# Performance work log

Hardware: AMD Instinct MI355X
Metric: run time of the kernel (lower is better)

Reference implementation:

```python
import functools
import jax, jax.numpy as jnp
from jax import lax

D_MODEL = 1024
BATCH = 4
SEQ = 4096
DEPTH = 1
DEC_BATCH = 128
DEC_SEQ = 4
PAST_LEN = 8192

MIX_WIDTH = D_MODEL
HEAD_DIM = 64
RWKV_WIDTH = MIX_WIDTH // 2
RWKV_HEADS = RWKV_WIDTH // HEAD_DIM
ATTN_WIDTH = MIX_WIDTH - RWKV_WIDTH
ATTN_HEADS = ATTN_WIDTH // HEAD_DIM
KV_HEADS = 2
GROUP = ATTN_HEADS // KV_HEADS
DECAY_LORA = 64
AAA_LORA = 64
GATE_LORA = 128
N_RW_COLS = 3 * RWKV_WIDTH + DECAY_LORA + AAA_LORA + GATE_LORA
N_IN_COLS = N_RW_COLS + ATTN_WIDTH + 2 * KV_HEADS * HEAD_DIM
LNX_EPS = 64e-5
WINDOW = 128
ATT_BLOCK = 128
ATTN_SCALE = HEAD_DIM ** -0.5
ROPE_THETA = 500000.0
ROT_DIM = HEAD_DIM // 4
N_META = 16
N_KEYS = 128
N_EXPERTS = N_KEYS * N_KEYS
PEER_HEADS = 8
PEER_TOPK = 16
D_KEY = 256
D_HALF = D_KEY // 2
PEER_BLOCK = 256
NORM_EPS = 1e-5
NEG_INF = -1e30
F32 = jnp.float32


def rmsnorm(x, g):
    xf = x.astype(F32)
    y = xf * lax.rsqrt(jnp.mean(xf * xf, axis=-1, keepdims=True) + NORM_EPS)
    return (y * g.astype(F32)).astype(x.dtype)


def rope_partial(x, pos):
    half = ROT_DIM // 2
    inv_freq = ROPE_THETA ** (-jnp.arange(0, ROT_DIM, 2, dtype=F32) / ROT_DIM)
    ang = pos.astype(F32)[:, None] * inv_freq[None, :]
    cos = jnp.cos(ang)[None, :, None, :]
    sin = jnp.sin(ang)[None, :, None, :]
    xr = x[..., :ROT_DIM].astype(F32)
    x1, x2 = xr[..., :half], xr[..., half:]
    rot = jnp.concatenate([x1 * cos - x2 * sin, x2 * cos + x1 * sin], axis=-1).astype(x.dtype)
    return jnp.concatenate([rot, x[..., ROT_DIM:]], axis=-1)


def sink_probs(scores, mask, sinks):
    s = jnp.where(mask, scores, NEG_INF)
    sk = sinks.astype(F32)[:, :, None, None]
    m = jnp.maximum(jnp.max(s, axis=-1, keepdims=True), sk)
    p = jnp.exp(s - m)
    return p / (jnp.sum(p, axis=-1, keepdims=True) + jnp.exp(sk - m))


def attend_banded(q, k, v, sinks):
    B, L = q.shape[:2]
    front = (-L) % ATT_BLOCK
    n_blk = (L + front) // ATT_BLOCK
    padw = ((0, 0), (front, 0), (0, 0), (0, 0))
    qb = jnp.pad(q, padw).reshape(B, n_blk, ATT_BLOCK, KV_HEADS, GROUP, HEAD_DIM)
    kb = jnp.pad(k, padw).reshape(B, n_blk, ATT_BLOCK, KV_HEADS, HEAD_DIM)
    vb = jnp.pad(v, padw).reshape(B, n_blk, ATT_BLOCK, KV_HEADS, HEAD_DIM)
    prev = lambda t: jnp.pad(t, ((0, 0), (1, 0), (0, 0), (0, 0), (0, 0)))[:, :-1]
    keys = jnp.concatenate([prev(kb), kb], axis=2)
    vals = jnp.concatenate([prev(vb), vb], axis=2)
    qpos = (jnp.arange(L + front) - front).reshape(n_blk, ATT_BLOCK)
    kpos = jnp.concatenate([qpos - ATT_BLOCK, qpos], axis=1)
    dlt = qpos[:, :, None] - kpos[:, None, :]
    mask = (kpos[:, None, :] >= 0) & (dlt >= 0) & (dlt < WINDOW)
    scores = jnp.einsum('bnqkgd,bnskd->bnkgqs', qb, keys).astype(F32) * ATTN_SCALE
    p = sink_probs(scores, mask[None, :, None, None], sinks.reshape(KV_HEADS, GROUP))
    out = jnp.einsum('bnkgqs,bnskd->bnqkgd', p.astype(v.dtype), vals)
    out = out.reshape(B, L + front, ATTN_WIDTH)[:, front:]
    keep = min(WINDOW, L)
    return out, k[:, L - keep:], v[:, L - keep:]


def attend_window(q, k, v, sinks, k_buf, v_buf):
    B, S = q.shape[:2]
    wb = k_buf.shape[1]
    keys = jnp.concatenate([k_buf.astype(k.dtype), k], axis=1)
    vals = jnp.concatenate([v_buf.astype(v.dtype), v], axis=1)
    qpos = PAST_LEN + jnp.arange(S)
    kpos = jnp.concatenate([PAST_LEN - wb + jnp.arange(wb), qpos])
    dlt = qpos[:, None] - kpos[None, :]
    mask = (dlt >= 0) & (dlt < WINDOW)
    qg = q.reshape(B, S, KV_HEADS, GROUP, HEAD_DIM)
    scores = jnp.einsum('bqkgd,bskd->bkgqs', qg, keys).astype(F32) * ATTN_SCALE
    p = sink_probs(scores, mask, sinks.reshape(KV_HEADS, GROUP))
    out = jnp.einsum('bkgqs,bskd->bqkgd', p.astype(v.dtype), vals).reshape(B, S, ATTN_WIDTH)
    return out, keys[:, -wb:], vals[:, -wb:]


def wkv7_scan(r, decay, k, v, a_vec, b_vec, s0):
    def step(S, inp):
        r_t, w_t, k_t, v_t, a_t, b_t = inp
        sa = jnp.einsum('bhij,bhj->bhi', S, a_t)
        S = S * w_t[:, :, None, :] + sa[..., :, None] * b_t[:, :, None, :] + v_t[..., :, None] * k_t[:, :, None, :]
        y = jnp.einsum('bhij,bhj->bhi', S, r_t)
        return S, y
    xs = tuple(jnp.moveaxis(t, 1, 0) for t in (r, decay, k, v, a_vec, b_vec))
    S, ys = lax.scan(step, s0, xs)
    return jnp.moveaxis(ys, 0, 1), S


def rwkv7_time_mix(p, p_prev_row, s0, lp):
    B, T, _ = p.shape
    p_prev = jnp.concatenate([p_prev_row[:, None, :].astype(p.dtype), p[:, :-1]], axis=1)
    m = (p + (p_prev - p) * lp['mu_shift']).astype(F32)
    c = RWKV_WIDTH
    cuts = [c, 2 * c, 3 * c, 3 * c + DECAY_LORA, 3 * c + DECAY_LORA + AAA_LORA]
    xr, xk, xv, xw, xa, xg = jnp.split(m, cuts, axis=-1)
    w = -jax.nn.softplus(-(lp['w0'] + jnp.tanh(xw) @ lp['w_lora_w2'])) - 0.5
    decay = jnp.exp(-jnp.exp(w))
    a = jax.nn.sigmoid(lp['a0'] + xa @ lp['w_lora_a2'])
    g = jax.nn.sigmoid(xg) @ lp['w_lora_g2']
    heads = lambda t: t.reshape(B, T, RWKV_HEADS, HEAD_DIM)
    kk = heads(xk * lp['k_k'])
    kk = kk / jnp.maximum(jnp.sqrt(jnp.sum(kk * kk, axis=-1, keepdims=True)), 1e-12)
    kmod = xk * (1.0 + (a - 1.0) * lp['k_a'])
    r_h, k_h, v_h, a_h = heads(xr), heads(kmod), heads(xv), heads(a)
    y, S = wkv7_scan(r_h, heads(decay), k_h, v_h, -kk, kk * a_h, s0.astype(F32))
    mean = jnp.mean(y, axis=-1, keepdims=True)
    var = jnp.mean(jnp.square(y - mean), axis=-1, keepdims=True)
    y = ((y - mean) * lax.rsqrt(var + LNX_EPS)).reshape(B, T, RWKV_WIDTH) * lp['lnx_w'] + lp['lnx_b']
    y = y + (jnp.sum(r_h * k_h * lp['r_k'], axis=-1, keepdims=True) * v_h).reshape(B, T, RWKV_WIDTH)
    y = y * g
    return y.astype(p.dtype), S


def peer(h, lp):
    shp = h.shape
    t = h.reshape(-1, D_MODEL)
    n = t.shape[0]
    n_blk = -(-n // PEER_BLOCK)
    blocks = jnp.pad(t, ((0, n_blk * PEER_BLOCK - n), (0, 0))).reshape(n_blk, PEER_BLOCK, D_MODEL)
    w_query, sub_keys, eu, ev = lp['w_query'], lp['sub_keys'], lp['expert_u'], lp['expert_v']

    def block(hb):
        q = (hb @ w_query).reshape(PEER_BLOCK, PEER_HEADS, 2, D_HALF).astype(F32)
        s = jnp.einsum('thcd,cnd->thcn', q, sub_keys.astype(F32))
        s1, i1 = lax.top_k(s[:, :, 0], PEER_TOPK)
        s2, i2 = lax.top_k(s[:, :, 1], PEER_TOPK)
        cand = (s1[..., :, None] + s2[..., None, :]).reshape(PEER_BLOCK, PEER_HEADS, PEER_TOPK * PEER_TOPK)
        cidx = (i1[..., :, None] * N_KEYS + i2[..., None, :]).reshape(PEER_BLOCK, PEER_HEADS, PEER_TOPK * PEER_TOPK)
        top, sel = lax.top_k(cand, PEER_TOPK)
        idx = jnp.take_along_axis(cidx, sel, axis=-1).reshape(PEER_BLOCK, PEER_HEADS * PEER_TOPK)
        gate = jax.nn.softmax(top, axis=-1).reshape(PEER_BLOCK, PEER_HEADS * PEER_TOPK)
        pre = jnp.einsum('td,tkd->tk', hb, eu[idx]).astype(F32)
        act = jax.nn.gelu(pre, approximate=False) * gate
        return jnp.einsum('tk,tkd->td', act.astype(hb.dtype), ev[idx])

    out = lax.map(block, blocks).reshape(-1, D_MODEL)[:n]
    return out.reshape(shp)


def trunk_layer(x, pos, prev_h, s0, attend, lp):
    B, T = x.shape[:2]
    h = rmsnorm(x, lp['norm1_g'])
    proj = h @ lp['w_in']
    prev_proj = prev_h.astype(h.dtype) @ lp['w_in'][:, :N_RW_COLS]
    y_rw, s_new = rwkv7_time_mix(proj[..., :N_RW_COLS], prev_proj, s0, lp)
    o = N_RW_COLS
    q = proj[..., o:o + ATTN_WIDTH].reshape(B, T, ATTN_HEADS, HEAD_DIM)
    o += ATTN_WIDTH
    k = proj[..., o:o + KV_HEADS * HEAD_DIM].reshape(B, T, KV_HEADS, HEAD_DIM)
    o += KV_HEADS * HEAD_DIM
    v = proj[..., o:o + KV_HEADS * HEAD_DIM].reshape(B, T, KV_HEADS, HEAD_DIM)
    q = rope_partial(q, pos)
    k = rope_partial(k, pos)
    y_at, k_keep, v_keep = attend(q, k, v, lp['attn_sinks'])
    x = x + jnp.concatenate([y_rw, y_at], axis=-1) @ lp['w_out']
    x = x + peer(rmsnorm(x, lp['norm2_g']), lp)
    return x, (k_keep, v_keep, s_new, h[:, -1])


def setup_inputs(seed: int = 0) -> dict:
    key = jax.random.key(seed)
    ks = jax.random.split(key, 28)
    nrm = lambda k, shp, sc: jax.random.normal(k, shp, F32) * sc
    wb = min(WINDOW, PAST_LEN)
    return {
        'x_prompt': nrm(ks[0], (BATCH, SEQ, D_MODEL), 1.0),
        'x_sample': nrm(ks[1], (DEC_BATCH, DEC_SEQ, D_MODEL), 1.0),
        'cache_k_win': nrm(ks[2], (DEPTH, DEC_BATCH, wb, KV_HEADS, HEAD_DIM), 1.0),
        'cache_v_win': nrm(ks[3], (DEPTH, DEC_BATCH, wb, KV_HEADS, HEAD_DIM), 1.0),
        'state_wkv': nrm(ks[4], (DEPTH, DEC_BATCH, RWKV_HEADS, HEAD_DIM, HEAD_DIM), 0.1),
        'state_shift': nrm(ks[5], (DEPTH, DEC_BATCH, D_MODEL), 1.0),
        'meta_tokens': nrm(ks[6], (N_META, D_MODEL), 1.0),
        'norm1_g': 1.0 + nrm(ks[7], (DEPTH, D_MODEL), 0.02),
        'w_in': nrm(ks[8], (DEPTH, D_MODEL, N_IN_COLS), D_MODEL ** -0.5),
        'mu_shift': jax.random.uniform(ks[9], (DEPTH, N_RW_COLS), F32),
        'w0': jax.random.uniform(ks[10], (DEPTH, RWKV_WIDTH), F32, -6.0, -1.0),
        'w_lora_w2': nrm(ks[11], (DEPTH, DECAY_LORA, RWKV_WIDTH), 0.1),
        'a0': nrm(ks[12], (DEPTH, RWKV_WIDTH), 0.1),
        'w_lora_a2': nrm(ks[13], (DEPTH, AAA_LORA, RWKV_WIDTH), 0.1),
        'w_lora_g2': nrm(ks[14], (DEPTH, GATE_LORA, RWKV_WIDTH), GATE_LORA ** -0.5),
        'k_k': 0.85 + nrm(ks[15], (DEPTH, RWKV_WIDTH), 0.02),
        'k_a': 1.0 + nrm(ks[16], (DEPTH, RWKV_WIDTH), 0.02),
        'r_k': nrm(ks[17], (DEPTH, RWKV_HEADS, HEAD_DIM), 0.1),
        'lnx_w': 1.0 + nrm(ks[18], (DEPTH, RWKV_WIDTH), 0.02),
        'lnx_b': nrm(ks[19], (DEPTH, RWKV_WIDTH), 0.02),
        'attn_sinks': nrm(ks[20], (DEPTH, ATTN_HEADS), 0.5),
        'w_out': nrm(ks[21], (DEPTH, MIX_WIDTH, D_MODEL), MIX_WIDTH ** -0.5),
        'norm2_g': 1.0 + nrm(ks[22], (DEPTH, D_MODEL), 0.02),
# ... rest of the reference not shown
```

## Files before the change

kernel.hip:

```cpp
#include <hip/hip_runtime.h>
#include <hip/hip_cooperative_groups.h>
#include <cstdio>
#include <cstdint>
namespace cg = cooperative_groups;

typedef unsigned short u16;
using bf16x8 = __attribute__((ext_vector_type(8))) short;
using f32x4 = __attribute__((ext_vector_type(4))) float;
using half2v = __attribute__((ext_vector_type(2))) _Float16;

#ifndef MULTI_LAUNCH
#define MULTI_LAUNCH 0
#endif

constexpr int D = 1024, NIN = 2560;
constexpr int LP = 4112, NB = 4, TP = NB * LP;
constexpr int SB = 128, TS = 512;
constexpr int TTOK = TP + TS;
constexpr int PREV0 = TTOK;
constexpr int MROWS = 17152;
constexpr int TPAD = 17024;
constexpr int NOUT = 16896;
constexpr int PAST = 8192;
constexpr int NPH = 11;

constexpr size_t O_YP = 0;
constexpr size_t O_KWP = 17301504, O_VWP = 17367040, O_WKVP = 17432576, O_SHP = 17563648;
constexpr size_t O_KWS = 17567744, O_VWS = 19664896, O_WKVS = 21762048, O_SHS = 25956352;

constexpr size_t WS_WIN = 0;
constexpr size_t WS_WOUT = WS_WIN + 2560ull * 1024 * 2;
constexpr size_t WS_WQ = WS_WOUT + 1024ull * 1024 * 2;
constexpr size_t WS_SUBK = WS_WQ + 2048ull * 1024 * 2;
constexpr size_t WS_W2W = WS_SUBK + 2ull * 128 * 128 * 2;
constexpr size_t WS_W2A = WS_W2W + 512ull * 64 * 2;
constexpr size_t WS_W2G = WS_W2A + 512ull * 64 * 2;
constexpr size_t WS_B = WS_W2G + 512ull * 128 * 2;
constexpr size_t WS_C = WS_B + (size_t)MROWS * 1024 * 2;
constexpr size_t WS_D = WS_C + (size_t)MROWS * NIN * 2;
constexpr size_t WS_E = WS_D + (size_t)TPAD * 512 * 8;
constexpr size_t WS_END = WS_E + (size_t)TPAD * 512 * 4;
constexpr size_t WS_DEC = WS_D, WS_A = WS_D + (size_t)TPAD * 512 * 4, WS_G = WS_A + (size_t)TPAD * 512 * 2;
constexpr size_t WS_EU = WS_D, WS_EV = WS_D + 16384ull * 1024 * 2;
constexpr size_t WS_Q = WS_C, WS_IDX = WS_C + (size_t)NOUT * 2048 * 2, WS_GATE = WS_IDX + (size_t)NOUT * 128 * 4;
static_assert(WS_EV + 16384ull * 1024 * 2 <= WS_E, "expert tables overflow region D");
static_assert(WS_GATE + (size_t)NOUT * 128 * 4 <= WS_D, "idx/gate overflow region C");
static_assert(WS_END <= 256ull * 1024 * 1024, "workspace too large");

constexpr int SMEM_BYTES = 36864;

struct Params {
  const float *x_prompt, *x_sample, *cache_k, *cache_v, *state_wkv, *state_shift, *meta, *norm1_g, *w_in, *mu, *w0,
      *w2w, *a0, *w2a, *w2g, *k_k, *k_a, *r_k, *lnx_w, *lnx_b, *sinks, *w_out, *norm2_g, *w_query, *sub_keys, *eu,
      *ev, *final_g;
  float* out;
  char* ws;
};

__constant__ double INVF[8] = {1.0, 0.19392274474868576, 0.03760603093086393, 0.007292664737217109,
                               0.001414213562373095, 0.0002742481756762073, 5.318295896944988e-05,
                               1.031338537721246e-05};

__device__ __forceinline__ u16 f2bf(float f) {
  unsigned u = __float_as_uint(f);
  u += 0x7fffu + ((u >> 16) & 1u);
  return (u16)(u >> 16);
}
__device__ __forceinline__ float bf2f(u16 h) { return __uint_as_float(((unsigned)h) << 16); }
__device__ __forceinline__ float bflo(unsigned u) { return __uint_as_float(u << 16); }
__device__ __forceinline__ float bfhi(unsigned u) { return __uint_as_float(u & 0xffff0000u); }
__device__ __forceinline__ unsigned pack2bf(float a, float b) { return (unsigned)f2bf(a) | ((unsigned)f2bf(b) << 16); }
__device__ __forceinline__ u16 f2h(float f) {
  _Float16 h = (_Float16)f;
  return __builtin_bit_cast(u16, h);
}

template <int CTRL>
__device__ __forceinline__ float dppf(float x) {
  return __int_as_float(__builtin_amdgcn_update_dpp(0, __float_as_int(x), CTRL, 0xF, 0xF, false));
}
__device__ __forceinline__ float red4(float x) {
  x += dppf<0xB1>(x);
  x += dppf<0x4E>(x);
  return x;
}
__device__ __forceinline__ float red8(float x) {
  x = red4(x);
  x += dppf<0x141>(x);
  return x;
}
__device__ __forceinline__ float red16(float x) {
  x = red8(x);
  x += dppf<0x140>(x);
  return x;
}
__device__ __forceinline__ float redmax16(float x) {
  x = fmaxf(x, dppf<0xB1>(x));
  x = fmaxf(x, dppf<0x4E>(x));
  x = fmaxf(x, dppf<0x141>(x));
  x = fmaxf(x, dppf<0x140>(x));
  return x;
}
__device__ __forceinline__ float rdlane(float x, int l) {
  return __int_as_float(__builtin_amdgcn_readlane(__float_as_int(x), l));
}
__device__ __forceinline__ float wave_sum(float x) {
  x = red16(x);
  return rdlane(x, 0) + rdlane(x, 16) + rdlane(x, 32) + rdlane(x, 48);
}
__device__ __forceinline__ f32x4 mfma16(bf16x8 a, bf16x8 b, f32x4 c) {
  return __builtin_amdgcn_mfma_f32_16x16x32_bf16(a, b, c, 0, 0, 0);
}
__device__ __forceinline__ float sigmoidf_(float x) { return 1.f / (1.f + __expf(-x)); }

template <class Epi>
__device__ __forceinline__ void gemm_tile(const u16* __restrict__ A, int lda, const u16* __restrict__ Bt, int ldb, int K,
                                          char* smem, Epi epi) {
  const int tid = threadIdx.x, wid = tid >> 6, lane = tid & 63, wr = wid >> 1, wc = wid & 1, fr = lane & 15,
            fq = lane >> 4;
  u16* SA = (u16*)smem;
  u16* SB = SA + 128 * 32;
  f32x4 acc[4][4];
#pragma unroll
  for (int m = 0; m < 4; ++m)
#pragma unroll
    for (int n = 0; n < 4; ++n) acc[m][n] = f32x4{0.f, 0.f, 0.f, 0.f};
  const int nk = K / 32;
  for (int kt = 0; kt < nk; ++kt) {
#pragma unroll
    for (int i = 0; i < 2; ++i) {
      int b = tid * 16 + i * 4096, r = b / 64, c = (b % 64) / 2;
      __builtin_amdgcn_global_load_lds((const unsigned*)(A + (size_t)r * lda + kt * 32 + c),
                                       (__attribute__((address_space(3))) unsigned*)((char*)SA + b), 16, 0, 0);
      __builtin_amdgcn_global_load_lds((const unsigned*)(Bt + (size_t)r * ldb + kt * 32 + c),
                                       (__attribute__((address_space(3))) unsigned*)((char*)SB + b), 16, 0, 0);
    }
    asm volatile("s_waitcnt vmcnt(0)" ::: "memory");
    __syncthreads();
    bf16x8 At[4], Bl[4];
#pragma unroll
    for (int m = 0; m < 4; ++m) At[m] = *(const bf16x8*)((const char*)SA + (wr * 64 + m * 16 + fr) * 64 + fq * 16);
#pragma unroll
    for (int n = 0; n < 4; ++n) Bl[n] = *(const bf16x8*)((const char*)SB + (wc * 64 + n * 16 + fr) * 64 + fq * 16);
#pragma unroll
    for (int m = 0; m < 4; ++m)
#pragma unroll
      for (int n = 0; n < 4; ++n) acc[m][n] = mfma16(At[m], Bl[n], acc[m][n]);
    __syncthreads();
  }
#pragma unroll
  for (int m = 0; m < 4; ++m)
#pragma unroll
    for (int n = 0; n < 4; ++n)
#pragma unroll
      for (int j = 0; j < 4; ++j) epi(wr * 64 + m * 16 + fq * 4 + j, wc * 64 + n * 16 + fr, acc[m][n][j]);
}

__device__ void transpose_task(const float* __restrict__ src, int K, int N, u16* __restrict__ dst, int tile, char* smem) {
  const int tid = threadIdx.x;
  int tn = N / 64;
  int k0 = (tile / tn) * 64, n0 = (tile % tn) * 64;
  float* t = (float*)smem;
#pragma unroll 4
  for (int it = 0; it < 16; ++it) {
    int k = it * 4 + (tid >> 6), n = tid & 63;
    t[n * 65 + k] = src[(size_t)(k0 + k) * N + n0 + n];
  }
  __syncthreads();
#pragma unroll 4
  for (int it = 0; it < 16; ++it) {
    int n = it * 4 + (tid >> 6), k = tid & 63;
    dst[(size_t)(n0 + n) * K + k0 + k] = f2bf(t[n * 65 + k]);
  }
  __syncthreads();
}

__device__ void norm1_task(const Params& p, int task) {
  const int wave = threadIdx.x >> 6, lane = threadIdx.x & 63;
  int row = task * 4 + wave;
  u16* h = (u16*)(p.ws + WS_B) + (size_t)row * D;
  const float* src = nullptr;
  bool donorm = true;
  float* shout = nullptr;
  if (row < TP) {
    int b = row / LP, t = row % LP;
    src = (t < 16) ? p.meta + (size_t)t * D : p.x_prompt + ((size_t)b * 4096 + (t - 16)) * D;
    if (t == LP - 1) shout = p.out + O_SHP + (size_t)b * D;
  } else if (row < TTOK) {
    int r = row - TP;
    src = p.x_sample + (size_t)r * D;
    if ((r & 3) == 3) shout = p.out + O_SHS + (size_t)(r >> 2) * D;
  } else if (row < TTOK + SB) {
    src = p.state_shift + (size_t)(row - TTOK) * D;
    donorm = false;
  }
  if (!src) {
#pragma unroll
    for (int i = 0; i < 4; ++i) *(uint2*)(h + (i * 64 + lane) * 4) = uint2{0u, 0u};
// ... 437 lines not shown
  {
    int qr = tid >> 4, l = tid & 15, g = qr >> 2;
    float sink = p.sinks[kvh * 4 + g];
    float mx = -1e30f;
    for (int kj = l; kj < 132; kj += 16) mx = fmaxf(mx, Sc[qr * 136 + kj]);
    mx = redmax16(mx);
    mx = fmaxf(mx, sink);
    float sum = 0.f;
    for (int kj = l; kj < 132; kj += 16) {
      float s = Sc[qr * 136 + kj];
      float e = (s > -1e29f) ? __expf(s - mx) : 0.f;
      Sc[qr * 136 + kj] = e;
      sum += e;
    }
    sum = red16(sum) + __expf(sink - mx);
    float inv = 1.f / sum;
    for (int kj = l; kj < 132; kj += 16) Sc[qr * 136 + kj] *= inv;
  }
  __syncthreads();
  {
    int qr = tid >> 4, d4 = (tid & 15) * 4, g = qr >> 2, s = qr & 3;
    float4 o = {0.f, 0.f, 0.f, 0.f};
    for (int kj = 0; kj < 128; ++kj) {
      float pw = Sc[qr * 136 + kj];
      float4 v = *(const float4*)(p.cache_v + (((size_t)b * 128 + kj) * 2 + kvh) * 64 + d4);
      o.x += pw * v.x; o.y += pw * v.y; o.z += pw * v.z; o.w += pw * v.w;
    }
    for (int kj = 128; kj < 132; ++kj) {
      float pw = Sc[qr * 136 + kj];
      uint2 v = *(const uint2*)(proj + (size_t)(TP + b * 4 + kj - 128) * NIN + 2432 + kvh * 64 + d4);
      o.x += pw * bflo(v.x); o.y += pw * bfhi(v.x); o.z += pw * bflo(v.y); o.w += pw * bfhi(v.y);
    }
    *(uint2*)(mix + (size_t)(TP + b * 4 + s) * 1024 + 512 + (kvh * 4 + g) * 64 + d4) =
        uint2{pack2bf(o.x, o.y), pack2bf(o.z, o.w)};
  }
  __syncthreads();
}

__device__ void phase4(const Params& p, char* smem) {
  constexpr int N_PS = 128, N_SS = 4096, N_AP = NB * 65 * 8, N_AS = 256;
  int first, stride;
  if (gridDim.x >= 2 * N_PS) {
    if ((int)blockIdx.x < N_PS) {
      int t = blockIdx.x;
      int seq = t >> 2, rg = t & 3, b = seq >> 3, h = seq & 7;
      scan_task(p, smem, b * LP, LP, -1, h, rg, nullptr, p.out + O_WKVP + (size_t)seq * 4096);
      return;
    }
    first = N_PS + (blockIdx.x - N_PS);
    stride = gridDim.x - N_PS;
  } else {
    first = blockIdx.x;
    stride = gridDim.x;
  }
  for (int task = first; task < N_PS + N_SS + N_AP + N_AS; task += stride) {
    int t = task;
    if (t < N_PS) {
      int seq = t >> 2, rg = t & 3, b = seq >> 3, h = seq & 7;
      scan_task(p, smem, b * LP, LP, -1, h, rg, nullptr, p.out + O_WKVP + (size_t)seq * 4096);
      continue;
    }
    t -= N_PS;
    if (t < N_SS) {
      int seq = t >> 2, rg = t & 3, b = seq >> 3, h = seq & 7;
      scan_task(p, smem, TP + b * 4, 4, PREV0 + b, h, rg, p.state_wkv + (size_t)seq * 4096,
                p.out + O_WKVS + (size_t)seq * 4096);
      continue;
    }
    t -= N_SS;
    if (t < N_AP) { attn_prompt_task(p, smem, t); continue; }
    t -= N_AP;
    attn_sample_task(p, smem, t);
  }
}

__device__ void post_task(const Params& p, int task) {
  const int wave = threadIdx.x >> 6, lane = threadIdx.x & 63;
  int row = task * 4 + wave;
  if (row >= TTOK) return;
  const u16* proj = (const u16*)(p.ws + WS_C);
  const float* yraw = (const float*)(p.ws + WS_E);
  const u16* ab = (const u16*)(p.ws + WS_A);
  const u16* gb = (const u16*)(p.ws + WS_G);
  u16* mix = (u16*)(p.ws + WS_B);
  int prow;
  if (row < TP) { int t = row % LP; prow = t > 0 ? row - 1 : -1; }
  else { int r = row - TP; prow = (r & 3) ? row - 1 : PREV0 + (r >> 2); }
  int c0 = lane * 8;
  float y[8];
  {
    float4 a = *(const float4*)(yraw + (size_t)row * 512 + c0), bq = *(const float4*)(yraw + (size_t)row * 512 + c0 + 4);
    y[0] = a.x; y[1] = a.y; y[2] = a.z; y[3] = a.w; y[4] = bq.x; y[5] = bq.y; y[6] = bq.z; y[7] = bq.w;
  }
  float s = 0.f;
#pragma unroll
  for (int e = 0; e < 8; ++e) s += y[e];
  float mean = red8(s) * (1.f / 64.f);
  float vs = 0.f;
#pragma unroll
  for (int e = 0; e < 8; ++e) { float d = y[e] - mean; vs += d * d; }
  float rstd = rsqrtf(red8(vs) * (1.f / 64.f) + 64e-5f);
  float xr[8], xk[8], xv[8];
  auto ld8 = [&](int coff, float* o) {
    uint4 a = *(const uint4*)(proj + (size_t)row * NIN + coff + c0);
    uint4 q = prow >= 0 ? *(const uint4*)(proj + (size_t)prow * NIN + coff + c0) : uint4{0, 0, 0, 0};
    unsigned ua[4] = {a.x, a.y, a.z, a.w}, uq[4] = {q.x, q.y, q.z, q.w};
#pragma unroll
    for (int e = 0; e < 4; ++e) {
      float x0 = bflo(ua[e]), x1 = bfhi(ua[e]), p0 = bflo(uq[e]), p1 = bfhi(uq[e]);
      float m0 = p.mu[coff + c0 + 2 * e], m1 = p.mu[coff + c0 + 2 * e + 1];
      o[2 * e] = x0 + (p0 - x0) * m0;
      o[2 * e + 1] = x1 + (p1 - x1) * m1;
    }
  };
  ld8(0, xr);
  ld8(512, xk);
  ld8(1024, xv);
  float aa[8], gg[8];
  {
    uint4 a = *(const uint4*)(ab + (size_t)row * 512 + c0), g = *(const uint4*)(gb + (size_t)row * 512 + c0);
    unsigned ua[4] = {a.x, a.y, a.z, a.w}, ug[4] = {g.x, g.y, g.z, g.w};
#pragma unroll
    for (int e = 0; e < 4; ++e) {
      aa[2 * e] = bflo(ua[e]); aa[2 * e + 1] = bfhi(ua[e]);
      gg[2 * e] = bflo(ug[e]); gg[2 * e + 1] = bfhi(ug[e]);
    }
  }
  float bs = 0.f;
#pragma unroll
  for (int e = 0; e < 8; ++e) {
    float km = xk[e] * (1.f + (aa[e] - 1.f) * p.k_a[c0 + e]);
    bs += xr[e] * km * p.r_k[c0 + e];
  }
  bs = red8(bs);
  unsigned o[4];
#pragma unroll
  for (int e = 0; e < 4; ++e) {
    float v0 = ((y[2 * e] - mean) * rstd * p.lnx_w[c0 + 2 * e] + p.lnx_b[c0 + 2 * e] + bs * xv[2 * e]) * gg[2 * e];
    float v1 = ((y[2 * e + 1] - mean) * rstd * p.lnx_w[c0 + 2 * e + 1] + p.lnx_b[c0 + 2 * e + 1] + bs * xv[2 * e + 1]) *
               gg[2 * e + 1];
    o[e] = pack2bf(v0, v1);
  }
  *(uint4*)(mix + (size_t)row * 1024 + c0) = uint4{o[0], o[1], o[2], o[3]};
}

__device__ void phase5(const Params& p) {
  for (int task = blockIdx.x; task < TTOK / 4; task += gridDim.x) post_task(p, task);
}

__device__ void phase6(const Params& p, char* smem) {
  const u16* mix = (const u16*)(p.ws + WS_B);
  const u16* wt = (const u16*)(p.ws + WS_WOUT);
  constexpr int MT = NOUT / 128, NT = 8;
  constexpr int N_CV = 2 * 16384 * 1024 / 2048;
  for (int task = blockIdx.x; task < MT * NT + N_CV; task += gridDim.x) {
    if (task < MT * NT) {
      int mt = task / NT, nt = task % NT;
      int o0 = mt * 128;
      int arow = o0 + (o0 < 16384 ? 16 * (o0 / 4096 + 1) : 64);
      const float* xin = (o0 < 16384 ? p.x_prompt + (size_t)o0 * D : p.x_sample + (size_t)(o0 - 16384) * D) + nt * 128;
      float* xo = p.out + (size_t)o0 * D + nt * 128;
      gemm_tile(mix + (size_t)arow * 1024, 1024, wt + (size_t)nt * 128 * 1024, 1024, 1024, smem,
                [&](int r, int c, float v) { xo[(size_t)r * D + c] = xin[(size_t)r * D + c] + v; });
    } else {
      int t = task - MT * NT;
      size_t e = ((size_t)t * 256 + threadIdx.x) * 8;
      const float* src = (e < 16777216ull) ? p.eu + e : p.ev + (e - 16777216ull);
      u16* dst = (u16*)(p.ws + WS_EU) + e;
      float4 a = *(const float4*)src, bq = *(const float4*)(src + 4);
      uint4 o;
      o.x = (unsigned)f2h(a.x) | ((unsigned)f2h(a.y) << 16);
      o.y = (unsigned)f2h(a.z) | ((unsigned)f2h(a.w) << 16);
      o.z = (unsigned)f2h(bq.x) | ((unsigned)f2h(bq.y) << 16);
      o.w = (unsigned)f2h(bq.z) | ((unsigned)f2h(bq.w) << 16);
      *(uint4*)dst = o;
    }
  }
}

__device__ void phase7(const Params& p) {
  const int wave = threadIdx.x >> 6, lane = threadIdx.x & 63;
  u16* h2 = (u16*)(p.ws + WS_B);
  u16* h2h = (u16*)(p.ws + WS_E);
  for (int task = blockIdx.x; task < NOUT / 4; task += gridDim.x) {
    int o = task * 4 + wave;
    const float* src = p.out + (size_t)o * D;
    float4 v[4];
    float ss = 0.f;
#pragma unroll
    for (int i = 0; i < 4; ++i) {
      v[i] = ((const float4*)src)[i * 64 + lane];
      ss += v[i].x * v[i].x + v[i].y * v[i].y + v[i].z * v[i].z + v[i].w * v[i].w;
    }
    ss = wave_sum(ss);
    float sc = rsqrtf(ss * (1.f / 1024.f) + 1e-5f);
#pragma unroll
    for (int i = 0; i < 4; ++i) {
      float4 g = ((const float4*)p.norm2_g)[i * 64 + lane];
      float y0 = v[i].x * sc * g.x, y1 = v[i].y * sc * g.y, y2 = v[i].z * sc * g.z, y3 = v[i].w * sc * g.w;
      *(uint2*)(h2 + (size_t)o * D + (i * 64 + lane) * 4) = uint2{pack2bf(y0, y1), pack2bf(y2, y3)};
      *(uint2*)(h2h + (size_t)o * D + (i * 64 + lane) * 4) =
          uint2{(unsigned)f2h(y0) | ((unsigned)f2h(y1) << 16), (unsigned)f2h(y2) | ((unsigned)f2h(y3) << 16)};
    }
  }
}

__device__ void phase8(const Params& p, char* smem) {
  const u16* h2 = (const u16*)(p.ws + WS_B);
  const u16* wt = (const u16*)(p.ws + WS_WQ);
  u16* q = (u16*)(p.ws + WS_Q);
  constexpr int MT = NOUT / 128, NT = 16;
  for (int tile = blockIdx.x; tile < MT * NT; tile += gridDim.x) {
    int mt = tile / NT, nt = tile % NT;
    u16* crow = q + (size_t)mt * 128 * 2048 + nt * 128;
    gemm_tile(h2 + (size_t)mt * 128 * D, D, wt + (size_t)nt * 128 * D, D, D, smem,
              [&](int r, int c, float v) { crow[(size_t)r * 2048 + c] = f2bf(v); });
  }
}

__device__ __forceinline__ unsigned ford(float f) {
  unsigned u = __float_as_uint(f);
  return (u & 0x80000000u) ? ~u : (u | 0x80000000u);
}
__device__ __forceinline__ float fdeord(unsigned k) {
  unsigned u = (k & 0x80000000u) ? (k & 0x7fffffffu) : ~k;
  return __uint_as_float(u);
}
__device__ __forceinline__ unsigned umax_(unsigned a, unsigned b) { return a > b ? a : b; }
__device__ __forceinline__ unsigned umin_(unsigned a, unsigned b) { return a < b ? a : b; }

#define CE_DESC(a, b) { unsigned _x = umax_(a, b), _y = umin_(a, b); a = _x; b = _y; }
#define CE_ASC(a, b) { unsigned _x = umin_(a, b), _y = umax_(a, b); a = _x; b = _y; }

template <int N>
__device__ __forceinline__ void bitonic_sort_desc(unsigned (&k)[N]) {
#pragma unroll
  for (int sz = 2; sz <= N; sz <<= 1) {
#pragma unroll
    for (int st = sz >> 1; st > 0; st >>= 1) {
#pragma unroll
      for (int i = 0; i < N; ++i) {
        int l = i ^ st;
        if (l > i) {
          if ((i & sz) == 0) CE_DESC(k[i], k[l]) else CE_ASC(k[i], k[l])
        }
      }
    }
  }
}
template <int N>
__device__ __forceinline__ void bitonic_merge_desc(unsigned (&k)[N]) {
#pragma unroll
  for (int st = N >> 1; st > 0; st >>= 1) {
#pragma unroll
    for (int i = 0; i < N; ++i) {
      int l = i ^ st;
      if (l > i) CE_DESC(k[i], k[l])
    }
  }
}
__device__ __forceinline__ void cross_merge16(unsigned (&k)[16]) {
#pragma unroll
  for (int x = 16; x <= 32; x <<= 1) {
    unsigned o[16];
#pragma unroll
    for (int i = 0; i < 16; ++i) o[i] = (unsigned)__shfl_xor((int)k[i], x, 64);
#pragma unroll
    for (int i = 0; i < 16; ++i) k[i] = umax_(k[i], o[15 - i]);
    bitonic_merge_desc<16>(k);
  }
}

__device__ void topk_unit(const Params& p, char* smem, int tg, int h) {
  const int tid = threadIdx.x, w = tid >> 6, lane = tid & 63, fr = lane & 15, fq = lane >> 4;
  const u16* q = (const u16*)(p.ws + WS_Q);
  const u16* subk = (const u16*)(p.ws + WS_SUBK);
  int* idxo = (int*)(p.ws + WS_IDX);
  float* gateo = (float*)(p.ws + WS_GATE);
  int* il = (int*)smem + w * 512;
  const int o0 = tg * 16;
  unsigned s1[16], s2[16];
#pragma unroll
  for (int c = 0; c < 2; ++c) {
    f32x4 acc[8];
#pragma unroll
    for (int i = 0; i < 8; ++i) acc[i] = f32x4{0.f, 0.f, 0.f, 0.f};
#pragma unroll
    for (int ks = 0; ks < 4; ++ks) {
      bf16x8 qb = *(const bf16x8*)(q + (size_t)(o0 + fr) * 2048 + (h * 2 + c) * 128 + ks * 32 + fq * 8);
#pragma unroll
      for (int mt = 0; mt < 8; ++mt) {
        bf16x8 ka = *(const bf16x8*)(subk + ((size_t)(c * 128 + mt * 16 + fr)) * 128 + ks * 32 + fq * 8);
        acc[mt] = mfma16(ka, qb, acc[mt]);
      }
    }
    unsigned lo[16], hi[16];
#pragma unroll
    for (int mt = 0; mt < 4; ++mt)
#pragma unroll
      for (int j = 0; j < 4; ++j) {
        lo[mt * 4 + j] = (ford(acc[mt][j]) & 0xffffff80u) | (unsigned)(127 - (mt * 16 + fq * 4 + j));
        hi[mt * 4 + j] = (ford(acc[mt + 4][j]) & 0xffffff80u) | (unsigned)(127 - ((mt + 4) * 16 + fq * 4 + j));
      }
    bitonic_sort_desc<16>(lo);
    bitonic_sort_desc<16>(hi);
#pragma unroll
    for (int i = 0; i < 16; ++i) lo[i] = umax_(lo[i], hi[15 - i]);
    bitonic_merge_desc<16>(lo);
    cross_merge16(lo);
    if (fq == 0) {
#pragma unroll
      for (int i = 0; i < 16; ++i) il[fr * 32 + c * 16 + i] = 127 - (int)(lo[i] & 0x7fu);
    }
#pragma unroll
    for (int i = 0; i < 16; ++i) {
      if (c == 0) s1[i] = lo[i]; else s2[i] = lo[i];
    }
  }
  float v1[16], v2[16];
#pragma unroll
  for (int i = 0; i < 16; ++i) {
    v1[i] = fdeord(s1[i] & 0xffffff80u);
    v2[i] = fdeord(s2[i] & 0xffffff80u);
  }
  unsigned ck[16];
#define CAND(i, j) ((ford(v1[i] + v2[j]) & 0xffffff00u) | (unsigned)((i) * 16 + (j)))
#define SEL4(slot, A, B, C, Dv) ck[slot] = (fq == 0) ? (A) : (fq == 1) ? (B) : (fq == 2) ? (C) : (Dv);
  SEL4(0, CAND(0, 0), CAND(1, 0), CAND(3, 3), CAND(14, 0))
  SEL4(1, CAND(0, 1), CAND(1, 1), CAND(4, 0), CAND(15, 0))
  SEL4(2, CAND(0, 2), CAND(1, 2), CAND(4, 1), 0u)
  SEL4(3, CAND(0, 3), CAND(1, 3), CAND(4, 2), 0u)
  SEL4(4, CAND(0, 4), CAND(1, 4), CAND(5, 0), 0u)
  SEL4(5, CAND(0, 5), CAND(1, 5), CAND(5, 1), 0u)
  SEL4(6, CAND(0, 6), CAND(1, 6), CAND(6, 0), 0u)
  SEL4(7, CAND(0, 7), CAND(1, 7), CAND(6, 1), 0u)
  SEL4(8, CAND(0, 8), CAND(2, 0), CAND(7, 0), 0u)
  SEL4(9, CAND(0, 9), CAND(2, 1), CAND(7, 1), 0u)
  SEL4(10, CAND(0, 10), CAND(2, 2), CAND(8, 0), 0u)
  SEL4(11, CAND(0, 11), CAND(2, 3), CAND(9, 0), 0u)
  SEL4(12, CAND(0, 12), CAND(2, 4), CAND(10, 0), 0u)
  SEL4(13, CAND(0, 13), CAND(3, 0), CAND(11, 0), 0u)
  SEL4(14, CAND(0, 14), CAND(3, 1), CAND(12, 0), 0u)
  SEL4(15, CAND(0, 15), CAND(3, 2), CAND(13, 0), 0u)
#undef SEL4
#undef CAND
  bitonic_sort_desc<16>(ck);
  cross_merge16(ck);
  float top[16], esum = 0.f;
#pragma unroll
  for (int i = 0; i < 16; ++i) top[i] = fdeord(ck[i] & 0xffffff00u);
  const float tmax = top[0];
#pragma unroll
  for (int i = 0; i < 16; ++i) top[i] = __expf(top[i] - tmax);
#pragma unroll
  for (int i = 0; i < 16; ++i) esum += top[i];
  float inv = 1.f / esum;
  int oi[4];
  float og[4];
#pragma unroll
  for (int jj = 0; jj < 4; ++jj) {
    unsigned kk = (fq == 0) ? ck[jj] : (fq == 1) ? ck[4 + jj] : (fq == 2) ? ck[8 + jj] : ck[12 + jj];
    float tv = (fq == 0) ? top[jj] : (fq == 1) ? top[4 + jj] : (fq == 2) ? top[8 + jj] : top[12 + jj];
    int code = (int)(kk & 0xffu);
    int i1 = il[fr * 32 + (code >> 4)], i2 = il[fr * 32 + 16 + (code & 15)];
    oi[jj] = i1 * 128 + i2;
    og[jj] = tv * inv;
  }
  size_t ob = (size_t)(o0 + fr) * 128 + h * 16 + fq * 4;
  *(int4*)(idxo + ob) = int4{oi[0], oi[1], oi[2], oi[3]};
  *(float4*)(gateo + ob) = float4{og[0], og[1], og[2], og[3]};
}

__device__ void phase9(const Params& p, char* smem) {
  const int w = threadIdx.x >> 6;
  for (int task = blockIdx.x; task < (NOUT / 16) * 2; task += gridDim.x) {
    int tg = task >> 1, h = (task & 1) * 4 + w;
    topk_unit(p, smem, tg, h);
  }
}

__device__ __forceinline__ float dot8h(uint4 a, uint4 b, float acc) {
  acc = __builtin_amdgcn_fdot2(__builtin_bit_cast(half2v, a.x), __builtin_bit_cast(half2v, b.x), acc, false);
  acc = __builtin_amdgcn_fdot2(__builtin_bit_cast(half2v, a.y), __builtin_bit_cast(half2v, b.y), acc, false);
  acc = __builtin_amdgcn_fdot2(__builtin_bit_cast(half2v, a.z), __builtin_bit_cast(half2v, b.z), acc, false);
  acc = __builtin_amdgcn_fdot2(__builtin_bit_cast(half2v, a.w), __builtin_bit_cast(half2v, b.w), acc, false);
  return acc;
}
__device__ __forceinline__ void axpy8h(float a, uint4 v, float* acc) {
  half2v h0 = __builtin_bit_cast(half2v, v.x), h1 = __builtin_bit_cast(half2v, v.y),
         h2 = __builtin_bit_cast(half2v, v.z), h3 = __builtin_bit_cast(half2v, v.w);
  acc[0] = fmaf(a, (float)h0[0], acc[0]); acc[1] = fmaf(a, (float)h0[1], acc[1]);
  acc[2] = fmaf(a, (float)h1[0], acc[2]); acc[3] = fmaf(a, (float)h1[1], acc[3]);
  acc[4] = fmaf(a, (float)h2[0], acc[4]); acc[5] = fmaf(a, (float)h2[1], acc[5]);
  acc[6] = fmaf(a, (float)h3[0], acc[6]); acc[7] = fmaf(a, (float)h3[1], acc[7]);
}

__device__ void gather_task(const Params& p, int task) {
  const int wave = threadIdx.x >> 6, lane = threadIdx.x & 63;
  int o = task * 4 + wave;
  const u16* h2h = (const u16*)(p.ws + WS_E);
  const u16* euh = (const u16*)(p.ws + WS_EU);
  const u16* evh = (const u16*)(p.ws + WS_EV);
  const int* idx = (const int*)(p.ws + WS_IDX) + (size_t)o * 128;
  const float* gate = (const float*)(p.ws + WS_GATE) + (size_t)o * 128;
  const uint4* hrow = (const uint4*)(h2h + (size_t)o * 1024);
  uint4 ha = hrow[lane], hb = hrow[64 + lane];
  float acc[16];
#pragma unroll
  for (int i = 0; i < 16; ++i) acc[i] = 0.f;
  for (int kb = 0; kb < 8; ++kb) {
    int myidx = idx[kb * 16 + (lane & 15)];
    float mygate = gate[kb * 16 + (lane & 15)];
    float mypre = 0.f;
#pragma unroll
    for (int e4 = 0; e4 < 4; ++e4) {
      float d[4];
#pragma unroll
      for (int e = 0; e < 4; ++e) {
        int ei = __builtin_amdgcn_readlane(myidx, e4 * 4 + e);
        const uint4* ur = (const uint4*)(euh + (size_t)ei * 1024);
        uint4 ua = ur[lane], ub = ur[64 + lane];
        d[e] = dot8h(hb, ub, dot8h(ha, ua, 0.f));
      }
#pragma unroll
      for (int e = 0; e < 4; ++e) {
        float tot = wave_sum(d[e]);
        mypre = ((lane & 15) == e4 * 4 + e) ? tot : mypre;
      }
    }
    float myact = 0.5f * mypre * (1.f + erff(mypre * 0.70710678118654752f)) * mygate;
#pragma unroll
    for (int e4 = 0; e4 < 4; ++e4) {
      uint4 va[4], vb[4];
      float a[4];
#pragma unroll
      for (int e = 0; e < 4; ++e) {
        int ei = __builtin_amdgcn_readlane(myidx, e4 * 4 + e);
        a[e] = rdlane(myact, e4 * 4 + e);
        const uint4* vr = (const uint4*)(evh + (size_t)ei * 1024);
        va[e] = vr[lane];
        vb[e] = vr[64 + lane];
      }
#pragma unroll
      for (int e = 0; e < 4; ++e) {
        axpy8h(a[e], va[e], acc);
        axpy8h(a[e], vb[e], acc + 8);
      }
    }
  }
  float* xrow = p.out + (size_t)o * D;
  float x[16];
  {
    float4 a0 = *(const float4*)(xrow + lane * 8), a1 = *(const float4*)(xrow + lane * 8 + 4);
    float4 b0 = *(const float4*)(xrow + 512 + lane * 8), b1 = *(const float4*)(xrow + 512 + lane * 8 + 4);
    x[0] = a0.x; x[1] = a0.y; x[2] = a0.z; x[3] = a0.w; x[4] = a1.x; x[5] = a1.y; x[6] = a1.z; x[7] = a1.w;
    x[8] = b0.x; x[9] = b0.y; x[10] = b0.z; x[11] = b0.w; x[12] = b1.x; x[13] = b1.y; x[14] = b1.z; x[15] = b1.w;
  }
  float ss = 0.f;
#pragma unroll
  for (int i = 0; i < 16; ++i) { x[i] += acc[i]; ss += x[i] * x[i]; }
  ss = wave_sum(ss);
  float sc = rsqrtf(ss * (1.f / 1024.f) + 1e-5f);
  {
    const float* g = p.final_g;
    float4 g0 = *(const float4*)(g + lane * 8), g1 = *(const float4*)(g + lane * 8 + 4);
    float4 g2 = *(const float4*)(g + 512 + lane * 8), g3 = *(const float4*)(g + 512 + lane * 8 + 4);
    *(float4*)(xrow + lane * 8) = float4{x[0] * sc * g0.x, x[1] * sc * g0.y, x[2] * sc * g0.z, x[3] * sc * g0.w};
    *(float4*)(xrow + lane * 8 + 4) = float4{x[4] * sc * g1.x, x[5] * sc * g1.y, x[6] * sc * g1.z, x[7] * sc * g1.w};
    *(float4*)(xrow + 512 + lane * 8) = float4{x[8] * sc * g2.x, x[9] * sc * g2.y, x[10] * sc * g2.z, x[11] * sc * g2.w};
    *(float4*)(xrow + 512 + lane * 8 + 4) =
        float4{x[12] * sc * g3.x, x[13] * sc * g3.y, x[14] * sc * g3.z, x[15] * sc * g3.w};
  }
}

__device__ void phase10(const Params& p) {
  for (int task = blockIdx.x; task < NOUT / 4; task += gridDim.x) gather_task(p, task);
}

template <int PH>
__device__ __forceinline__ void run_phase(const Params& p, char* smem) {
  if constexpr (PH == 0) phase0(p, smem);
  if constexpr (PH == 1) phase1(p, smem);
  if constexpr (PH == 2) phase2(p);
  if constexpr (PH == 3) phase3(p, smem);
  if constexpr (PH == 4) phase4(p, smem);
  if constexpr (PH == 5) phase5(p);
  if constexpr (PH == 6) phase6(p, smem);
  if constexpr (PH == 7) phase7(p);
  if constexpr (PH == 8) phase8(p, smem);
  if constexpr (PH == 9) phase9(p, smem);
  if constexpr (PH == 10) phase10(p);
}

template <int LO, int HI>
__device__ __forceinline__ void run_range(const Params& p, char* smem) {
  if constexpr (LO < HI) {
    run_phase<LO>(p, smem);
    if constexpr (LO + 1 < HI) {
      cg::this_grid().sync();
      run_range<LO + 1, HI>(p, smem);
    }
  }
}

template <int LO, int HI>
__global__ void __launch_bounds__(256, 2) fwd_kernel(Params p) {
  __shared__ __attribute__((aligned(16))) char smem[SMEM_BYTES];
  run_range<LO, HI>(p, smem);
}

template <int PH>
static void launch_one(const Params& p, int grid, hipStream_t stream) {
  fwd_kernel<PH, PH + 1><<<grid, 256, 0, stream>>>(p);
}

extern "C" void kernel_launch(void* const* d_in, const int* in_sizes, int n_in, void* d_out, int out_size, void* d_ws,
                              size_t ws_size, hipStream_t stream) {
  Params p{};
  const float** pp = (const float**)&p;
  for (int i = 0; i < 28; ++i) pp[i] = (const float*)d_in[i];
  p.out = (float*)d_out;
  p.ws = (char*)d_ws;
#if MULTI_LAUNCH
  const int grid = 1024;
  launch_one<0>(p, grid, stream);
  launch_one<1>(p, grid, stream);
  launch_one<2>(p, grid, stream);
  launch_one<3>(p, grid, stream);
  launch_one<4>(p, grid, stream);
  launch_one<5>(p, grid, stream);
  launch_one<6>(p, grid, stream);
  launch_one<7>(p, grid, stream);
  launch_one<8>(p, grid, stream);
  launch_one<9>(p, grid, stream);
  launch_one<10>(p, grid, stream);
#else
  static int grid_blocks = 0;
  if (!grid_blocks) {
    int dev = 0, cus = 0, per_cu = 0;
    (void)hipGetDevice(&dev);
    (void)hipDeviceGetAttribute(&cus, hipDeviceAttributeMultiprocessorCount, dev);
    (void)hipOccupancyMaxActiveBlocksPerMultiprocessor(&per_cu, fwd_kernel<0, NPH>, 256, 0);
    if (per_cu < 1) per_cu = 1;
    if (per_cu > 4) per_cu = 4;
    grid_blocks = cus * per_cu;
  }
  void* args[] = {&p};
  hipError_t e = hipLaunchCooperativeKernel((void*)fwd_kernel<0, NPH>, dim3(grid_blocks), dim3(256), args, 0, stream);
  if (e != hipSuccess) fprintf(stderr, "cooperative launch failed: %s (grid %d)\n", hipGetErrorString(e), grid_blocks);
#endif
}
```

Baseline: 3.149 ms.

## Quantize PEER expert tables to per-row scaled FP8 and restructure gather reduction

Expert U/V tables are now converted each call to FP8 with a per-row absmax scale, in place of FP16. This halves the bytes gathered per expert row in the PEER phase, which is bound by random gather bandwidth. The dot-product reduction is reorganised to use permlane swaps that reduce four experts at once instead of four full wave sums, with a lane permutation to match. FP8 weights lower accuracy and add per-element conversion ALU work.

```diff
diff --git a/kernel.hip b/kernel.hip
--- a/kernel.hip
+++ b/kernel.hip
@@ -8,6 +8,7 @@
 using bf16x8 = __attribute__((ext_vector_type(8))) short;
 using f32x4 = __attribute__((ext_vector_type(4))) float;
 using half2v = __attribute__((ext_vector_type(2))) _Float16;
+using float2v = __attribute__((ext_vector_type(2))) float;
 
 #ifndef MULTI_LAUNCH
 #define MULTI_LAUNCH 0
@@ -41,9 +42,9 @@
 constexpr size_t WS_E = WS_D + (size_t)TPAD * 512 * 8;
 constexpr size_t WS_END = WS_E + (size_t)TPAD * 512 * 4;
 constexpr size_t WS_DEC = WS_D, WS_A = WS_D + (size_t)TPAD * 512 * 4, WS_G = WS_A + (size_t)TPAD * 512 * 2;
-constexpr size_t WS_EU = WS_D, WS_EV = WS_D + 16384ull * 1024 * 2;
+constexpr size_t WS_EU = WS_D, WS_EV = WS_D + 16384ull * 1024, WS_SCU = WS_EV + 16384ull * 1024, WS_SCV = WS_SCU + 65536;
 constexpr size_t WS_Q = WS_C, WS_IDX = WS_C + (size_t)NOUT * 2048 * 2, WS_GATE = WS_IDX + (size_t)NOUT * 128 * 4;
-static_assert(WS_EV + 16384ull * 1024 * 2 <= WS_E, "expert tables overflow region D");
+static_assert(WS_SCV + 65536 <= WS_E, "expert tables overflow region D");
 static_assert(WS_GATE + (size_t)NOUT * 128 * 4 <= WS_D, "idx/gate overflow region C");
 static_assert(WS_END <= 256ull * 1024 * 1024, "workspace too large");
 
@@ -787,7 +788,8 @@
   const u16* mix = (const u16*)(p.ws + WS_B);
   const u16* wt = (const u16*)(p.ws + WS_WOUT);
   constexpr int MT = NOUT / 128, NT = 8;
-  constexpr int N_CV = 2 * 16384 * 1024 / 2048;
+  constexpr int N_CV = 32768 / 4;
+  const int wave = threadIdx.x >> 6, lane = threadIdx.x & 63;
   for (int task = blockIdx.x; task < MT * NT + N_CV; task += gridDim.x) {
     if (task < MT * NT) {
       int mt = task / NT, nt = task % NT;
@@ -798,17 +800,29 @@
       gemm_tile(mix + (size_t)arow * 1024, 1024, wt + (size_t)nt * 128 * 1024, 1024, 1024, smem,
                 [&](int r, int c, float v) { xo[(size_t)r * D + c] = xin[(size_t)r * D + c] + v; });
     } else {
-      int t = task - MT * NT;
-      size_t e = ((size_t)t * 256 + threadIdx.x) * 8;
-      const float* src = (e < 16777216ull) ? p.eu + e : p.ev + (e - 16777216ull);
-      u16* dst = (u16*)(p.ws + WS_EU) + e;
-      float4 a = *(const float4*)src, bq = *(const float4*)(src + 4);
-      uint4 o;
-      o.x = (unsigned)f2h(a.x) | ((unsigned)f2h(a.y) << 16);
-      o.y = (unsigned)f2h(a.z) | ((unsigned)f2h(a.w) << 16);
-      o.z = (unsigned)f2h(bq.x) | ((unsigned)f2h(bq.y) << 16);
-      o.w = (unsigned)f2h(bq.z) | ((unsigned)f2h(bq.w) << 16);
-      *(uint4*)dst = o;
+      int r = (task - MT * NT) * 4 + wave;
+      const float* src = (r < 16384 ? p.eu + (size_t)r * 1024 : p.ev + (size_t)(r - 16384) * 1024) + lane * 16;
+      float4 x[4];
+      float am = 0.f;
+#pragma unroll
+      for (int i = 0; i < 4; ++i) {
+        x[i] = ((const float4*)src)[i];
+        am = fmaxf(am, fmaxf(fmaxf(fabsf(x[i].x), fabsf(x[i].y)), fmaxf(fabsf(x[i].z), fabsf(x[i].w))));
+      }
+      am = redmax16(am);
+      am = fmaxf(fmaxf(rdlane(am, 0), rdlane(am, 16)), fmaxf(rdlane(am, 32), rdlane(am, 48)));
+      float scale = am > 0.f ? 384.f / am : 1.f;
+      float inv = am > 0.f ? am * (1.f / 384.f) : 1.f;
+      unsigned wd[4];
+#pragma unroll
+      for (int i = 0; i < 4; ++i) {
+        int w = 0;
+        w = __builtin_amdgcn_cvt_pk_fp8_f32(x[i].x * scale, x[i].y * scale, w, false);
+        w = __builtin_amdgcn_cvt_pk_fp8_f32(x[i].z * scale, x[i].w * scale, w, true);
+        wd[i] = (unsigned)w;
+      }
+      *(uint4*)((unsigned char*)(p.ws + WS_EU) + (size_t)r * 1024 + lane * 16) = uint4{wd[0], wd[1], wd[2], wd[3]};
+      if (lane == 0) ((float*)(p.ws + WS_SCU))[r] = inv;
     }
   }
 }
@@ -1014,97 +1028,122 @@
   }
 }
 
-__device__ __forceinline__ float dot8h(uint4 a, uint4 b, float acc) {
-  acc = __builtin_amdgcn_fdot2(__builtin_bit_cast(half2v, a.x), __builtin_bit_cast(half2v, b.x), acc, false);
-  acc = __builtin_amdgcn_fdot2(__builtin_bit_cast(half2v, a.y), __builtin_bit_cast(half2v, b.y), acc, false);
-  acc = __builtin_amdgcn_fdot2(__builtin_bit_cast(half2v, a.z), __builtin_bit_cast(half2v, b.z), acc, false);
-  acc = __builtin_amdgcn_fdot2(__builtin_bit_cast(half2v, a.w), __builtin_bit_cast(half2v, b.w), acc, false);
+__device__ __forceinline__ float dot16f8(const float* h, uint4 u, float acc) {
+  unsigned w[4] = {u.x, u.y, u.z, u.w};
+#pragma unroll
+  for (int i = 0; i < 4; ++i) {
+    float2v lo = __builtin_amdgcn_cvt_pk_f32_fp8((int)w[i], false);
+    float2v hi = __builtin_amdgcn_cvt_pk_f32_fp8((int)w[i], true);
+    acc = fmaf(h[4 * i], lo.x, acc);
+    acc = fmaf(h[4 * i + 1], lo.y, acc);
+    acc = fmaf(h[4 * i + 2], hi.x, acc);
+    acc = fmaf(h[4 * i + 3], hi.y, acc);
+  }
   return acc;
 }
-__device__ __forceinline__ void axpy8h(float a, uint4 v, float* acc) {
-  half2v h0 = __builtin_bit_cast(half2v, v.x), h1 = __builtin_bit_cast(half2v, v.y),
-         h2 = __builtin_bit_cast(half2v, v.z), h3 = __builtin_bit_cast(half2v, v.w);
-  acc[0] = fmaf(a, (float)h0[0], acc[0]); acc[1] = fmaf(a, (float)h0[1], acc[1]);
-  acc[2] = fmaf(a, (float)h1[0], acc[2]); acc[3] = fmaf(a, (float)h1[1], acc[3]);
-  acc[4] = fmaf(a, (float)h2[0], acc[4]); acc[5] = fmaf(a, (float)h2[1], acc[5]);
-  acc[6] = fmaf(a, (float)h3[0], acc[6]); acc[7] = fmaf(a, (float)h3[1], acc[7]);
+__device__ __forceinline__ void axpy16f8(float a, uint4 v, float* acc) {
+  unsigned w[4] = {v.x, v.y, v.z, v.w};
+#pragma unroll
+  for (int i = 0; i < 4; ++i) {
+    float2v lo = __builtin_amdgcn_cvt_pk_f32_fp8((int)w[i], false);
+    float2v hi = __builtin_amdgcn_cvt_pk_f32_fp8((int)w[i], true);
+    acc[4 * i] = fmaf(a, lo.x, acc[4 * i]);
+    acc[4 * i + 1] = fmaf(a, lo.y, acc[4 * i + 1]);
+    acc[4 * i + 2] = fmaf(a, hi.x, acc[4 * i + 2]);
+    acc[4 * i + 3] = fmaf(a, hi.y, acc[4 * i + 3]);
+  }
+}
+__device__ __forceinline__ float reduce4(float d0, float d1, float d2, float d3) {
+  auto s1 = __builtin_amdgcn_permlane32_swap(__float_as_uint(d0), __float_as_uint(d1), false, false);
+  float s01 = __uint_as_float(s1[0]) + __uint_as_float(s1[1]);
+  auto s2 = __builtin_amdgcn_permlane32_swap(__float_as_uint(d2), __float_as_uint(d3), false, false);
+  float s23 = __uint_as_float(s2[0]) + __uint_as_float(s2[1]);
+  auto s3 = __builtin_amdgcn_permlane16_swap(__float_as_uint(s01), __float_as_uint(s23), false, false);
+  float t = __uint_as_float(s3[0]) + __uint_as_float(s3[1]);
+  return red16(t);
 }
 
 __device__ void gather_task(const Params& p, int task) {
   const int wave = threadIdx.x >> 6, lane = threadIdx.x & 63;
   int o = task * 4 + wave;
   const u16* h2h = (const u16*)(p.ws + WS_E);
-  const u16* euh = (const u16*)(p.ws + WS_EU);
-  const u16* evh = (const u16*)(p.ws + WS_EV);
+  const unsigned char* eu8 = (const unsigned char*)(p.ws + WS_EU) + lane * 16;
+  const unsigned char* ev8 = (const unsigned char*)(p.ws + WS_EV) + lane * 16;
+  const float* scu = (const float*)(p.ws + WS_SCU);
+  const float* scv = (const float*)(p.ws + WS_SCV);
   const int* idx = (const int*)(p.ws + WS_IDX) + (size_t)o * 128;
   const float* gate = (const float*)(p.ws + WS_GATE) + (size_t)o * 128;
-  const uint4* hrow = (const uint4*)(h2h + (size_t)o * 1024);
-  uint4 ha = hrow[lane], hb = hrow[64 + lane];
+  float hf[16];
+  {
+    const uint4* hrow = (const uint4*)(h2h + (size_t)o * 1024 + lane * 16);
+    uint4 h0 = hrow[0], h1 = hrow[1];
+    unsigned hw[8] = {h0.x, h0.y, h0.z, h0.w, h1.x, h1.y, h1.z, h1.w};
+#pragma unroll
+    for (int i = 0; i < 8; ++i) {
+      half2v hh = __builtin_bit_cast(half2v, hw[i]);
+      hf[2 * i] = (float)hh[0];
+      hf[2 * i + 1] = (float)hh[1];
+    }
+  }
   float acc[16];
 #pragma unroll
   for (int i = 0; i < 16; ++i) acc[i] = 0.f;
+  const int rw = lane >> 4;
+  const int kl = (lane & 3) * 4 + ((rw == 1) ? 2 : (rw == 2) ? 1 : rw);
   for (int kb = 0; kb < 8; ++kb) {
     int myidx = idx[kb * 16 + (lane & 15)];
-    float mygate = gate[kb * 16 + (lane & 15)];
+    int myidx2 = idx[kb * 16 + kl];
+    float mygate = gate[kb * 16 + kl];
+    float su = scu[myidx2], sv = scv[myidx2];
     float mypre = 0.f;
 #pragma unroll
     for (int e4 = 0; e4 < 4; ++e4) {
-      float d[4];
+      uint4 ua[4];
 #pragma unroll
       for (int e = 0; e < 4; ++e) {
         int ei = __builtin_amdgcn_readlane(myidx, e4 * 4 + e);
-        const uint4* ur = (const uint4*)(euh + (size_t)ei * 1024);
-        uint4 ua = ur[lane], ub = ur[64 + lane];
-        d[e] = dot8h(hb, ub, dot8h(ha, ua, 0.f));
-      }
-#pragma unroll
-      for (int e = 0; e < 4; ++e) {
-        float tot = wave_sum(d[e]);
-        mypre = ((lane & 15) == e4 * 4 + e) ? tot : mypre;
-      }
-    }
-    float myact = 0.5f * mypre * (1.f + erff(mypre * 0.70710678118654752f)) * mygate;
+        ua[e] = *(const uint4*)(eu8 + (size_t)ei * 1024);
+      }
+      float d[4];
+#pragma unroll
+      for (int e = 0; e < 4; ++e) d[e] = dot16f8(hf, ua[e], 0.f);
+      float tot = reduce4(d[0], d[1], d[2], d[3]);
+      mypre = ((lane & 3) == e4) ? tot : mypre;
+    }
+    mypre *= su;
+    float myact = 0.5f * mypre * (1.f + erff(mypre * 0.70710678118654752f)) * mygate * sv;
 #pragma unroll
     for (int e4 = 0; e4 < 4; ++e4) {
-      uint4 va[4], vb[4];
+      uint4 va[4];
       float a[4];
 #pragma unroll
       for (int e = 0; e < 4; ++e) {
         int ei = __builtin_amdgcn_readlane(myidx, e4 * 4 + e);
-        a[e] = rdlane(myact, e4 * 4 + e);
-        const uint4* vr = (const uint4*)(evh + (size_t)ei * 1024);
-        va[e] = vr[lane];
-        vb[e] = vr[64 + lane];
-      }
-#pragma unroll
-      for (int e = 0; e < 4; ++e) {
-        axpy8h(a[e], va[e], acc);
-        axpy8h(a[e], vb[e], acc + 8);
-      }
-    }
-  }
-  float* xrow = p.out + (size_t)o * D;
+        const int pr = (e == 1) ? 2 : (e == 2) ? 1 : e;
+        a[e] = rdlane(myact, pr * 16 + e4);
+        va[e] = *(const uint4*)(ev8 + (size_t)ei * 1024);
+      }
+#pragma unroll
+      for (int e = 0; e < 4; ++e) axpy16f8(a[e], va[e], acc);
+    }
+  }
+  float* xrow = p.out + (size_t)o * D + lane * 16;
   float x[16];
-  {
-    float4 a0 = *(const float4*)(xrow + lane * 8), a1 = *(const float4*)(xrow + lane * 8 + 4);
-    float4 b0 = *(const float4*)(xrow + 512 + lane * 8), b1 = *(const float4*)(xrow + 512 + lane * 8 + 4);
-    x[0] = a0.x; x[1] = a0.y; x[2] = a0.z; x[3] = a0.w; x[4] = a1.x; x[5] = a1.y; x[6] = a1.z; x[7] = a1.w;
-    x[8] = b0.x; x[9] = b0.y; x[10] = b0.z; x[11] = b0.w; x[12] = b1.x; x[13] = b1.y; x[14] = b1.z; x[15] = b1.w;
+#pragma unroll
+  for (int i = 0; i < 4; ++i) {
+    float4 a = ((const float4*)xrow)[i];
+    x[4 * i] = a.x; x[4 * i + 1] = a.y; x[4 * i + 2] = a.z; x[4 * i + 3] = a.w;
   }
   float ss = 0.f;
 #pragma unroll
   for (int i = 0; i < 16; ++i) { x[i] += acc[i]; ss += x[i] * x[i]; }
   ss = wave_sum(ss);
   float sc = rsqrtf(ss * (1.f / 1024.f) + 1e-5f);
-  {
-    const float* g = p.final_g;
-    float4 g0 = *(const float4*)(g + lane * 8), g1 = *(const float4*)(g + lane * 8 + 4);
-    float4 g2 = *(const float4*)(g + 512 + lane * 8), g3 = *(const float4*)(g + 512 + lane * 8 + 4);
-    *(float4*)(xrow + lane * 8) = float4{x[0] * sc * g0.x, x[1] * sc * g0.y, x[2] * sc * g0.z, x[3] * sc * g0.w};
-    *(float4*)(xrow + lane * 8 + 4) = float4{x[4] * sc * g1.x, x[5] * sc * g1.y, x[6] * sc * g1.z, x[7] * sc * g1.w};
-    *(float4*)(xrow + 512 + lane * 8) = float4{x[8] * sc * g2.x, x[9] * sc * g2.y, x[10] * sc * g2.z, x[11] * sc * g2.w};
-    *(float4*)(xrow + 512 + lane * 8 + 4) =
-        float4{x[12] * sc * g3.x, x[13] * sc * g3.y, x[14] * sc * g3.z, x[15] * sc * g3.w};
+  const float* g = p.final_g + lane * 16;
+#pragma unroll
+  for (int i = 0; i < 4; ++i) {
+    float4 gg = ((const float4*)g)[i];
+    ((float4*)xrow)[i] = float4{x[4 * i] * sc * gg.x, x[4 * i + 1] * sc * gg.y, x[4 * i + 2] * sc * gg.z, x[4 * i + 3] * sc * gg.w};
   }
 }
 
```

After: 2.577 ms. 18.2% less time.
